# Optimization experiments

Hardware: AMD Instinct MI355X
Metric: run time of the kernel (lower is better)

## Reference

```python
"""Hybrid bidirectional encoder layer (Hymba-style parallel head groups).

One combined input projection feeds two token mixers that read the same
pre-RMSNormed input:
  A) differential attention (4 heads, two softmax maps per head, learned lambda)
  B) windowed grouped-query attention (8 q heads / 2 kv heads, +-128 window,
     learned per-head sink logit), evaluated in banded 128-query blocks.
Both mixers use QK RMS-norm and a shared T5 relative-position bias table
(32 bidirectional log-spaced buckets, one column per attention head).
Their outputs are concatenated and sent through one output projection.
The channel mixer is a gated MLP with a centred depthwise conv (width 3)
on the gate branch before SiLU.

Inputs : x_prompt (BATCH, SEQ, D_MODEL), x_sample (DEC_BATCH, DEC_SEQ, D_MODEL)
Outputs: (y_prompt (BATCH, SEQ, D_MODEL), y_sample (DEC_BATCH, DEC_SEQ, D_MODEL))
"""
import math
import jax, jax.numpy as jnp
from jax import lax

D_MODEL = 1024
BATCH = 8
SEQ = 2048
DEPTH = 1
DEC_BATCH = 16
DEC_SEQ = 2048

HEAD_DIM = 64
DIFF_HEADS = 4
WIN_HEADS = 8
WIN_KV_HEADS = 2
WIN_GROUP = WIN_HEADS // WIN_KV_HEADS
WINDOW = 128
BLOCK = 128
N_BUCKETS = 32
MAX_DISTANCE = 128
N_BIAS_HEADS = DIFF_HEADS + WIN_HEADS
D_FF = 2816
CONV_WIDTH = 3
EPS = 1e-6
NEG_INF = -1e30

DIFF_QK_W = DIFF_HEADS * 2 * HEAD_DIM
DIFF_V_W = DIFF_HEADS * 2 * HEAD_DIM
WIN_Q_W = WIN_HEADS * HEAD_DIM
WIN_KV_W = WIN_KV_HEADS * HEAD_DIM
D_IN = 2 * DIFF_QK_W + DIFF_V_W + WIN_Q_W + 2 * WIN_KV_W
D_MIX = DIFF_V_W + WIN_Q_W
SPLIT_POINTS = (DIFF_QK_W, 2 * DIFF_QK_W, 2 * DIFF_QK_W + DIFF_V_W,
                2 * DIFF_QK_W + DIFF_V_W + WIN_Q_W,
                2 * DIFF_QK_W + DIFF_V_W + WIN_Q_W + WIN_KV_W)


def rms_norm(x, g):
    xf = x.astype(jnp.float32)
    y = xf * lax.rsqrt(jnp.mean(xf * xf, axis=-1, keepdims=True) + EPS)
    return (y * g.astype(jnp.float32)).astype(x.dtype)


def rel_bucket(rel):
    """T5 bidirectional relative-position bucket; rel = key_pos - query_pos."""
    nb = N_BUCKETS // 2
    max_exact = nb // 2
    ret = jnp.where(rel > 0, nb, 0)
    n = jnp.abs(rel)
    nf = jnp.maximum(n, 1).astype(jnp.float32)
    large = max_exact + (jnp.log(nf / max_exact) / math.log(MAX_DISTANCE / max_exact)
                         * (nb - max_exact)).astype(jnp.int32)
    large = jnp.minimum(large, nb - 1)
    return ret + jnp.where(n < max_exact, n, large)


def diff_attention(q, k, v, bias_table, lam):
    """q,k: (B,S,H,2,D) normed; v: (B,S,H,2D). Dense bidirectional, swept in query blocks."""
    B, S = q.shape[0], q.shape[1]
    nb = S // BLOCK
    scale = HEAD_DIM ** -0.5
    table = bias_table[:, :DIFF_HEADS]
    kpos = jnp.arange(S)
    qb = q.reshape(B, nb, BLOCK, DIFF_HEADS, 2, HEAD_DIM).transpose(1, 0, 2, 3, 4, 5)
    lam32 = lam.astype(jnp.float32)

    def one_block(args):
        n, qblk = args
        qpos = n * BLOCK + jnp.arange(BLOCK)
        bias = table[rel_bucket(kpos[None, :] - qpos[:, None])]
        s = jnp.einsum('bqhmd,bkhmd->bhmqk', qblk, k).astype(jnp.float32) * scale
        s = s + bias.transpose(2, 0, 1)[None, :, None].astype(jnp.float32)
        p = jax.nn.softmax(s, axis=-1)
        a = p[:, :, 0] - lam32 * p[:, :, 1]
        return jnp.einsum('bhqk,bkhe->bqhe', a.astype(v.dtype), v)

    out = lax.map(one_block, (jnp.arange(nb), qb))
    return out.transpose(1, 0, 2, 3, 4).reshape(B, S, DIFF_HEADS, 2 * HEAD_DIM)


def window_attention(q, k, v, bias_table, sink):
    """q: (B,S,HQ,D); k,v: (B,S,HKV,D). Banded blocks, +-WINDOW, sink logit per head."""
    B, S = q.shape[0], q.shape[1]
    nb = S // BLOCK
    scale = HEAD_DIM ** -0.5
    qb = q.reshape(B, nb, BLOCK, WIN_KV_HEADS, WIN_GROUP, HEAD_DIM)

    def band(t):
        tp = jnp.pad(t, ((0, 0), (BLOCK, BLOCK), (0, 0), (0, 0)))
        tp = tp.reshape(B, nb + 2, BLOCK, WIN_KV_HEADS, HEAD_DIM)
        return jnp.concatenate([tp[:, :-2], tp[:, 1:-1], tp[:, 2:]], axis=2)

    kb, vb = band(k), band(v)
    qi = jnp.arange(BLOCK)
    kj = jnp.arange(3 * BLOCK) - BLOCK
    rel = kj[None, :] - qi[:, None]
    bias = bias_table[rel_bucket(rel)][..., DIFF_HEADS:]
    bias = bias.transpose(2, 0, 1).reshape(WIN_KV_HEADS, WIN_GROUP, BLOCK, 3 * BLOCK)
    kpos = jnp.arange(nb)[:, None] * BLOCK + kj[None, :]
    valid = ((jnp.abs(rel) <= WINDOW)[None]
             & (kpos >= 0)[:, None, :] & (kpos < S)[:, None, :])
    s = jnp.einsum('bnqhgd,bnkhd->bnhgqk', qb, kb).astype(jnp.float32) * scale
    s = s + bias[None, None].astype(jnp.float32)
    s = jnp.where(valid[None, :, None, None], s, NEG_INF)
    sink_col = jnp.broadcast_to(
        sink.astype(jnp.float32).reshape(1, 1, WIN_KV_HEADS, WIN_GROUP, 1, 1),
        s.shape[:-1] + (1,))
    p = jax.nn.softmax(jnp.concatenate([s, sink_col], axis=-1), axis=-1)[..., :-1]
    out = jnp.einsum('bnhgqk,bnkhd->bnqhgd', p.astype(v.dtype), vb)
    return out.reshape(B, S, WIN_HEADS * HEAD_DIM)


def dwconv_centered(u, w, b):
    """Depthwise conv over positions, width CONV_WIDTH, centred, zero padded. u: (B,S,C)."""
    S = u.shape[1]
    pad = CONV_WIDTH // 2
    up = jnp.pad(u, ((0, 0), (pad, pad), (0, 0)))
    return sum(up[:, i:i + S] * w[i] for i in range(CONV_WIDTH)) + b


def encoder_layer(x, layer_idx, norm_attn_g, w_in, diff_q_norm_g, diff_k_norm_g,
                  diff_lambda_q1, diff_lambda_k1, diff_lambda_q2, diff_lambda_k2,
                  diff_subln_g, win_q_norm_g, win_k_norm_g, win_sink, rel_bias,
                  w_out, norm_ffn_g, w_gate, w_up, conv_w, conv_b, w_down):
    B, S = x.shape[0], x.shape[1]
    h = rms_norm(x, norm_attn_g)
    proj = h @ w_in
    dq, dk, dv, wq, wk, wv = jnp.split(proj, SPLIT_POINTS, axis=-1)

    dq = rms_norm(dq.reshape(B, S, DIFF_HEADS, 2, HEAD_DIM), diff_q_norm_g)
    dk = rms_norm(dk.reshape(B, S, DIFF_HEADS, 2, HEAD_DIM), diff_k_norm_g)
    dv = dv.reshape(B, S, DIFF_HEADS, 2 * HEAD_DIM)
    lam_init = 0.8 - 0.6 * math.exp(-0.3 * layer_idx)
    lam = (jnp.exp(jnp.sum(diff_lambda_q1.astype(jnp.float32) * diff_lambda_k1.astype(jnp.float32)))
           - jnp.exp(jnp.sum(diff_lambda_q2.astype(jnp.float32) * diff_lambda_k2.astype(jnp.float32)))
           + lam_init)
    o_a = diff_attention(dq, dk, dv, rel_bias, lam)
    o_a = (rms_norm(o_a, diff_subln_g) * (1.0 - lam_init)).reshape(B, S, DIFF_V_W)

    wq = rms_norm(wq.reshape(B, S, WIN_HEADS, HEAD_DIM), win_q_norm_g)
    wk = rms_norm(wk.reshape(B, S, WIN_KV_HEADS, HEAD_DIM), win_k_norm_g)
    wv = wv.reshape(B, S, WIN_KV_HEADS, HEAD_DIM)
    o_b = window_attention(wq, wk, wv, rel_bias, win_sink)

    x = x + jnp.concatenate([o_a, o_b], axis=-1) @ w_out

    h = rms_norm(x, norm_ffn_g)
    u = dwconv_centered(h @ w_gate, conv_w, conv_b)
    x = x + (jax.nn.silu(u) * (h @ w_up)) @ w_down
    return x


def setup_inputs(seed: int = 0) -> dict:
    key = jax.random.key(seed)
    ks = jax.random.split(key, 22)
    f32 = jnp.float32

    def nrm(k, shape, scale):
        return jax.random.normal(k, shape, f32) * scale

    def gain(k, shape):
        return 1.0 + 0.05 * jax.random.normal(k, shape, f32)

    return {
        'x_prompt': nrm(ks[0], (BATCH, SEQ, D_MODEL), 1.0),
        'x_sample': nrm(ks[1], (DEC_BATCH, DEC_SEQ, D_MODEL), 1.0),
        'norm_attn_g': gain(ks[2], (DEPTH, D_MODEL)),
        'w_in': nrm(ks[3], (DEPTH, D_MODEL, D_IN), D_MODEL ** -0.5),
        'diff_q_norm_g': gain(ks[4], (DEPTH, HEAD_DIM)),
        'diff_k_norm_g': gain(ks[5], (DEPTH, HEAD_DIM)),
        'diff_lambda_q1': nrm(ks[6], (DEPTH, HEAD_DIM), 0.1),
        'diff_lambda_k1': nrm(ks[7], (DEPTH, HEAD_DIM), 0.1),
        'diff_lambda_q2': nrm(ks[8], (DEPTH, HEAD_DIM), 0.1),
        'diff_lambda_k2': nrm(ks[9], (DEPTH, HEAD_DIM), 0.1),
        'diff_subln_g': gain(ks[10], (DEPTH, 2 * HEAD_DIM)),
        'win_q_norm_g': gain(ks[11], (DEPTH, HEAD_DIM)),
        'win_k_norm_g': gain(ks[12], (DEPTH, HEAD_DIM)),
        'win_sink': nrm(ks[13], (DEPTH, WIN_HEADS), 0.5),
        'rel_bias': nrm(ks[14], (N_BUCKETS, N_BIAS_HEADS), 0.5),
        'w_out': nrm(ks[15], (DEPTH, D_MIX, D_MODEL), D_MIX ** -0.5),
        'norm_ffn_g': gain(ks[16], (DEPTH, D_MODEL)),
        'w_gate': nrm(ks[17], (DEPTH, D_MODEL, D_FF), D_MODEL ** -0.5),
        'w_up': nrm(ks[18], (DEPTH, D_MODEL, D_FF), D_MODEL ** -0.5),
        'conv_w': nrm(ks[19], (DEPTH, CONV_WIDTH, D_FF), CONV_WIDTH ** -0.5),
        'conv_b': nrm(ks[20], (DEPTH, D_FF), 0.02),
        'w_down': nrm(ks[21], (DEPTH, D_FF, D_MODEL), D_FF ** -0.5),
    }


def reference(x_prompt, x_sample, norm_attn_g, w_in, diff_q_norm_g, diff_k_norm_g,
              diff_lambda_q1, diff_lambda_k1, diff_lambda_q2, diff_lambda_k2,
              diff_subln_g, win_q_norm_g, win_k_norm_g, win_sink, rel_bias,
              w_out, norm_ffn_g, w_gate, w_up, conv_w, conv_b, w_down):
    def run(x):
        for l in range(DEPTH):
            x = encoder_layer(
                x, l, norm_attn_g[l], w_in[l], diff_q_norm_g[l], diff_k_norm_g[l],
                diff_lambda_q1[l], diff_lambda_k1[l], diff_lambda_q2[l], diff_lambda_k2[l],
                diff_subln_g[l], win_q_norm_g[l], win_k_norm_g[l], win_sink[l], rel_bias,
                w_out[l], norm_ffn_g[l], w_gate[l], w_up[l], conv_w[l], conv_b[l], w_down[l])
        return x

    y_prompt = run(x_prompt)
    y_sample = run(x_sample)
    return (y_prompt, y_sample)
```

## Files before the change

### kernel.hip

```cpp
#include <hip/hip_runtime.h>
#include <hip/hip_bf16.h>
#include <cstdio>
#include <cstdint>

#ifndef MK_N_LAUNCHES
#define MK_N_LAUNCHES 1
#endif

#define LAS __attribute__((address_space(3)))
#define GAS __attribute__((address_space(1)))
typedef unsigned short bf16_t;
typedef short bf16x8 __attribute__((ext_vector_type(8)));
typedef short s16x4 __attribute__((ext_vector_type(4)));
typedef float f32x2 __attribute__((ext_vector_type(2)));
typedef float f32x4 __attribute__((ext_vector_type(4)));
typedef float f32x16 __attribute__((ext_vector_type(16)));
typedef unsigned u32x2 __attribute__((ext_vector_type(2)));
typedef unsigned u32x4 __attribute__((ext_vector_type(4)));
typedef __bf16 bf16x2_t __attribute__((ext_vector_type(2)));

constexpr int DM = 1024, SEQ = 2048, NSEQ = 24, NTOK = NSEQ * SEQ, TOK_P = 8 * SEQ;
constexpr int DIN = 2304, DFF = 2816;
constexpr int C_DQ = 0, C_DK = 512, C_DV = 1024, C_WQ = 1536, C_WK = 2048, C_WV = 2176;
constexpr int NBH = 12;
constexpr float EPS = 1e-6f, LOG2E = 1.4426950408889634f, QSCALE = 0.125f * LOG2E;
constexpr float LAM_INIT = 0.2f;
constexpr int NWAVES = 8;

__device__ __forceinline__ unsigned cvtpk(float lo, float hi) { f32x2 v = {lo, hi}; bf16x2_t b = __builtin_convertvector(v, bf16x2_t); return __builtin_bit_cast(unsigned, b); }
__device__ __forceinline__ u32x4 pack8(f32x4 a, f32x4 b) { u32x4 w; w.x = cvtpk(a[0], a[1]); w.y = cvtpk(a[2], a[3]); w.z = cvtpk(b[0], b[1]); w.w = cvtpk(b[2], b[3]); return w; }
__device__ __forceinline__ float dot4(f32x4 a) { return (a[0] * a[0] + a[1] * a[1]) + (a[2] * a[2] + a[3] * a[3]); }

namespace pg8 {
constexpr int BM = 256, BK = 64, HALF = 128, HTB = HALF * BK * 2, STAGE_BYTES = 8 * HTB, NXCD = 8, WGM = 8;
__host__ __device__ __forceinline__ int lds_byte(int r, int c) { const int st = (r >> 4) * 2 + (c >> 5), rr = r & 15, cc = c & 31, ob = rr * 64 + cc * 2; return st * 1024 + (ob ^ (((ob >> 9) & 1) << 5)); }
__host__ __device__ __forceinline__ void stage_rc(int b, int& R, int& C) { const int st = b / 1024, sb = b % 1024, swz = sb ^ (((sb >> 9) & 1) << 5); R = (st >> 1) * 16 + swz / 64; C = (st & 1) * 32 + (swz % 64) / 2; }
__host__ __device__ __forceinline__ int perm32(int rho) { const int n = rho >> 4, i = rho & 15; return 8 * (i >> 2) + 4 * n + (i & 3); }

typedef int v4i32_t __attribute__((ext_vector_type(4)));
struct Unit { int pm, pn; };
struct Gemm { const bf16_t* A; const bf16_t* Bt; int K; int arows; };

struct StaticOrder {
    int nM, nN, nwg, G, c, rev;
    __device__ void init(int nM_, int nN_, int G_, int c_, int rev_ = 0) { nM = nM_; nN = nN_; nwg = nM * nN; G = G_; c = c_; rev = rev_; }
    __device__ bool next(int i, Unit& u) const {
        const int nr = (nwg - c + G - 1) / G; if (i >= nr) return false;
        const long L = (long)(rev ? nr - 1 - i : i) * G + c;
        int wgid = (int)L; { const int q = nwg / NXCD, r = nwg % NXCD, xcd = wgid % NXCD, off = wgid / NXCD; wgid = (xcd < r ? xcd * (q + 1) : r * (q + 1) + (xcd - r) * q) + off; }
        const int nig = WGM * nN, gid = wgid / nig, fm = gid * WGM, gsz = (nM - fm) < WGM ? (nM - fm) : WGM;
        u.pm = fm + ((wgid % nig) % gsz); u.pn = (wgid % nig) / gsz; return true;
    }
};


struct EpiProj {
    static constexpr bool PERM = true;
    bf16_t* P; const LAS float* gl;
    __device__ __forceinline__ void pre(const Unit&, int, int) const {}
    __device__ __forceinline__ void operator()(const f32x4 (&acc)[2][2][4][2], const Unit& u, int wr, int wc, int fr, int fq, int lane) const {
        const int gidx = u.pn * 4 + wc;
        int gsel = -1; float sc = 1.f;
        if (gidx < 8) { gsel = 0; sc = QSCALE; } else if (gidx < 16) { gsel = 1; } else if (gidx < 24) { } else if (gidx < 32) { gsel = 2; sc = QSCALE; } else if (gidx < 34) { gsel = 3; }
        const bool nrm = gsel >= 0; const LAS float* gain = gl + (nrm ? gsel : 0) * 64;
        f32x4 gv[2][2];
#pragma unroll
        for (int bj = 0; bj < 2; ++bj)
#pragma unroll
            for (int n = 0; n < 2; ++n) gv[bj][n] = nrm ? *(const LAS f32x4*)(gain + 32 * bj + 8 * fq + 4 * n) * sc : (f32x4){1.f, 1.f, 1.f, 1.f};
        bf16_t* base = P + (size_t)(u.pm * BM + wr * 64 + fr) * DIN + gidx * 64 + 8 * fq;
#pragma unroll
        for (int ai = 0; ai < 2; ++ai)
#pragma unroll
            for (int m = 0; m < 4; ++m) {
                f32x4 v00 = acc[ai][0][m][0], v01 = acc[ai][0][m][1], v10 = acc[ai][1][m][0], v11 = acc[ai][1][m][1];
                float rn = 1.f;
                if (nrm) { float ss = (dot4(v00) + dot4(v01)) + (dot4(v10) + dot4(v11)); ss += __shfl_xor(ss, 16); ss += __shfl_xor(ss, 32); rn = __builtin_amdgcn_rsqf(ss * (1.0f / 64.0f) + EPS); }
                v00 = v00 * rn * gv[0][0]; v01 = v01 * rn * gv[0][1]; v10 = v10 * rn * gv[1][0]; v11 = v11 * rn * gv[1][1];
                bf16_t* rowp = base + (size_t)(ai * HALF + m * 16) * DIN;
                const u32x4 pa = pack8(v00, v01), pb = pack8(v10, v11);
                u32x4 px; px.x = (unsigned)__builtin_amdgcn_mov_dpp((int)pb.x, 0x128, 0xf, 0xf, true); px.y = (unsigned)__builtin_amdgcn_mov_dpp((int)pb.y, 0x128, 0xf, 0xf, true);
                px.z = (unsigned)__builtin_amdgcn_mov_dpp((int)pb.z, 0x128, 0xf, 0xf, true); px.w = (unsigned)__builtin_amdgcn_mov_dpp((int)pb.w, 0x128, 0xf, 0xf, true);
                const bool hi8 = (fr & 8) != 0;
                bf16_t* r1p = base + (size_t)(ai * HALF + m * 16 - (hi8 ? 8 : 0)) * DIN + (hi8 ? 32 : 0);
                bf16_t* r2p = base + (size_t)(ai * HALF + m * 16 + (hi8 ? 0 : 8)) * DIN + (hi8 ? 0 : 32);
                *(u32x4*)(r1p) = hi8 ? px : pa; *(u32x4*)(r2p) = hi8 ? pa : px;
            }
    }
};

struct EpiOut {
    static constexpr bool PERM = true;
    const bf16_t* __restrict__ xb; const float* __restrict__ rms; bf16_t* __restrict__ x1b; float* __restrict__ ssq; LAS float* xl;
    __device__ __forceinline__ void pre(const Unit&, int, int) const {}
    __device__ __forceinline__ void operator()(const f32x4 (&acc)[2][2][4][2], const Unit& u, int wr, int wc, int fr, int fq, int lane) const {
        asm volatile("" : "+v"(fr), "+v"(fq));
        const int rowbase = u.pm * BM;
        const int col0 = u.pn * BM + wc * 64 + 8 * fq;
        const bool hi8 = (fr & 8) != 0;
#pragma unroll
        for (int ai = 0; ai < 2; ++ai) {
            u32x4 xv[4][2]; float rr[4];
#pragma unroll
            for (int m = 0; m < 4; ++m) { const size_t row = (size_t)(rowbase + ai * HALF + wr * 64 + m * 16 + fr);
                rr[m] = rms[row];
#pragma unroll
                for (int bj = 0; bj < 2; ++bj) xv[m][bj] = *(const u32x4*)(xb + row * DM + col0 + bj * 32); }
#pragma unroll
            for (int m = 0; m < 4; ++m) {
                const int rl = ai * HALF + wr * 64 + m * 16 + fr; float s = 0.f; u32x4 pk[2];
#pragma unroll
                for (int bj = 0; bj < 2; ++bj) { const u32x4 w = xv[m][bj];
                    f32x4 x0, x1;
                    x0[0] = __uint_as_float(w.x << 16); x0[1] = __uint_as_float(w.x & 0xffff0000u); x0[2] = __uint_as_float(w.y << 16); x0[3] = __uint_as_float(w.y & 0xffff0000u);
                    x1[0] = __uint_as_float(w.z << 16); x1[1] = __uint_as_float(w.z & 0xffff0000u); x1[2] = __uint_as_float(w.w << 16); x1[3] = __uint_as_float(w.w & 0xffff0000u);
                    const f32x4 o0 = x0 * rr[m] + acc[ai][bj][m][0], o1 = x1 * rr[m] + acc[ai][bj][m][1];
                    pk[bj] = pack8(o0, o1);
                    s += dot4(o0) + dot4(o1); }
                u32x4 px; px.x = (unsigned)__builtin_amdgcn_mov_dpp((int)pk[1].x, 0x128, 0xf, 0xf, true); px.y = (unsigned)__builtin_amdgcn_mov_dpp((int)pk[1].y, 0x128, 0xf, 0xf, true);
                px.z = (unsigned)__builtin_amdgcn_mov_dpp((int)pk[1].z, 0x128, 0xf, 0xf, true); px.w = (unsigned)__builtin_amdgcn_mov_dpp((int)pk[1].w, 0x128, 0xf, 0xf, true);
                bf16_t* r1p = x1b + (size_t)(rowbase + rl - (hi8 ? 8 : 0)) * DM + col0 + (hi8 ? 32 : 0);
                bf16_t* r2p = x1b + (size_t)(rowbase + rl + (hi8 ? 0 : 8)) * DM + col0 + (hi8 ? 0 : 32);
                *(u32x4*)(r1p) = hi8 ? px : pk[0]; *(u32x4*)(r2p) = hi8 ? pk[0] : px;
                s += __shfl_xor(s, 16); s += __shfl_xor(s, 32);
                if (fq == 0) xl[rl * 4 + wc] = s;
            }
        }
        asm volatile("s_waitcnt lgkmcnt(0)" ::: "memory"); __builtin_amdgcn_s_barrier(); asm volatile("" ::: "memory");
        const int t = (wr * 4 + wc) * 64 + lane;
        if (t < 256) { const f32x4 q = *(const LAS f32x4*)(xl + t * 4); ssq[(size_t)(rowbase + t) * 4 + u.pn] = (q[0] + q[1]) + (q[2] + q[3]); }
    }
};

__device__ __forceinline__ float dpp8(float x) { return __builtin_bit_cast(float, __builtin_amdgcn_mov_dpp(__builtin_bit_cast(int, x), 0x128, 0xf, 0xf, true)); }
struct EpiDown {
    static constexpr bool PERM = true;
    const bf16_t* __restrict__ x1b; float* __restrict__ out;
    __device__ __forceinline__ void pre(const Unit&, int, int) const {}
    __device__ __forceinline__ void operator()(const f32x4 (&acc)[2][2][4][2], const Unit& u, int wr, int wc, int fr, int fq, int lane) const {
        const int col0 = u.pn * BM + wc * 32 + 8 * fq; const bool hi8 = (fr & 8) != 0;
        u32x4 w[2][4][2];
#pragma unroll
        for (int ai = 0; ai < 2; ++ai)
#pragma unroll
            for (int m = 0; m < 4; ++m) { const size_t off = (size_t)(u.pm * BM + ai * HALF + wr * 64 + m * 16 + fr) * DM + col0;
#pragma unroll
                for (int bj = 0; bj < 2; ++bj) w[ai][m][bj] = *(const u32x4*)(x1b + off + bj * HALF); }
#pragma unroll
        for (int ai = 0; ai < 2; ++ai)
#pragma unroll
            for (int m = 0; m < 4; ++m) { const size_t off = (size_t)(u.pm * BM + ai * HALF + wr * 64 + m * 16 + fr) * DM + col0;
#pragma unroll
                for (int bj = 0; bj < 2; ++bj) { const u32x4 ww = w[ai][m][bj];
                    f32x4 r0, r1;
                    r0[0] = __uint_as_float(ww.x << 16); r0[1] = __uint_as_float(ww.x & 0xffff0000u); r0[2] = __uint_as_float(ww.y << 16); r0[3] = __uint_as_float(ww.y & 0xffff0000u);
                    r1[0] = __uint_as_float(ww.z << 16); r1[1] = __uint_as_float(ww.z & 0xffff0000u); r1[2] = __uint_as_float(ww.w << 16); r1[3] = __uint_as_float(ww.w & 0xffff0000u);
                    const f32x4 q0 = r0 + acc[ai][bj][m][0], q1 = r1 + acc[ai][bj][m][1];
                    f32x4 qx; qx[0] = dpp8(q1[0]); qx[1] = dpp8(q1[1]); qx[2] = dpp8(q1[2]); qx[3] = dpp8(q1[3]);
// ... 500 lines not shown
#pragma unroll
      for (int t = 0; t < 6; ++t) { const int k0 = kbase + 64 * t; if (k0 >= 0 && k0 < SEQ) { *(LAS bf16x8*)(lds + W_K + t * 8192 + kst) = kreg[t]; *(LAS bf16x8*)(lds + W_V + t * 8192 + vst) = vreg[t]; } }
    }
    __syncthreads();
    const int g = wid >> 1, hq = 4 * kvh + g;
    LAS float* li_l = (LAS float*)(lds + W_WS) + wid * 64;
    const LAS float* tbg = tbw + g * 512;
    const int vbw = (int)(uintptr_t)(lds + W_V) + v_rd_base(lane);
#pragma unroll 1
    for (int jb = 0; jb < 2; ++jb) {
        const int ql = 64 * (wid & 1) + 32 * jb;
        const bf16_t* Qw = P + (rowbase + q0 + ql + r32) * PITCH + C_WQ + hq * 64 + hi * 8;
        bf16x8 qr[4];
#pragma unroll
        for (int d0 = 0; d0 < 4; ++d0) qr[d0] = *(const bf16x8*)(Qw + d0 * 16);
        float l_reg = 0.f;
        f32x16 o[2]; o[0] = f32x16{}; o[1] = f32x16{};
        const int t_lo = ql >> 6;
#pragma unroll 1
        for (int t = t_lo; t < t_lo + 5; ++t) {
            const int k0 = kbase + 64 * t; if (k0 < 0 || k0 >= SEQ) continue;
            const int d_ = 64 * t - 128 - ql;
            const LAS float* t_ = tbg + (d_ + 256 + 4 * hi - r32);
            f32x16 p0, p1;
#pragma unroll
            for (int r = 0; r < 16; ++r) { p0[r] = t_[(r & 3) + 8 * (r >> 2)]; p1[r] = t_[32 + (r & 3) + 8 * (r >> 2)]; }
            qkt64(p0, p1, lds + W_K + t * 8192, qr, r32, hi);
#pragma unroll
            for (int r = 0; r < 16; ++r) { p0[r] = __builtin_amdgcn_exp2f(p0[r]); p1[r] = __builtin_amdgcn_exp2f(p1[r]); }
            bf16x8 pa0, pa1, pa2, pa3;
            {
                float ps = 0;
#pragma unroll
                for (int r = 0; r < 16; ++r) ps += p0[r];
#pragma unroll
                for (int r = 0; r < 16; ++r) ps += p1[r];
                l_reg += ps;
#define PK4(Pv, BASE, OUT) do { unsigned a0 = cvtpk(Pv[BASE + 0], Pv[BASE + 1]), a1 = cvtpk(Pv[BASE + 2], Pv[BASE + 3]);   \
    unsigned b0 = cvtpk(Pv[BASE + 4], Pv[BASE + 5]), b1 = cvtpk(Pv[BASE + 6], Pv[BASE + 7]);                              \
    auto r0 = __builtin_amdgcn_permlane32_swap(a0, b0, false, false); auto r1 = __builtin_amdgcn_permlane32_swap(a1, b1, false, false); \
    u32x4 w = {r0[0], r1[0], r0[1], r1[1]}; OUT = __builtin_bit_cast(bf16x8, w); } while (0)
                PK4(p0, 0, pa0); PK4(p0, 8, pa1); PK4(p1, 0, pa2); PK4(p1, 8, pa3);
#undef PK4
            }
            const int vb = vbw + t * 8192;
            pv_one<2, 0>(o[0], vb, pa0, pa1, pa2, pa3); pv_one<2, 1>(o[1], vb, pa0, pa1, pa2, pa3);
        }
        { auto rr = __builtin_amdgcn_permlane32_swap(__float_as_uint(l_reg), __float_as_uint(l_reg), false, false); l_reg = 1.0f + __uint_as_float(rr[0]) + __uint_as_float(rr[1]); }
        int ln = lane; asm volatile("" : "+v"(ln));
        const int r32e = ln & 31, hie = ln >> 5;
        if (hie == 0) li_l[r32e] = l_reg; asm volatile("s_waitcnt lgkmcnt(0)" ::: "memory");
        float rli[16];
#pragma unroll
        for (int r = 0; r < 16; ++r) rli[r] = __builtin_amdgcn_rcpf(li_l[crow(r, hie)]);
        LAS bf16_t* stg = (LAS bf16_t*)(lds + W_OST + wid * 4096);
#pragma unroll
        for (int r = 0; r < 16; ++r) { const int orow = crow(r, hie);
#pragma unroll
            for (int d0 = 0; d0 < 2; ++d0) stg[orow * 64 + d0 * 32 + r32e] = (bf16_t)(cvtpk(o[d0][r] * rli[r], 0.f) & 0xffffu); }
        asm volatile("s_waitcnt lgkmcnt(0)" ::: "memory");
        bf16_t* Ow = O + (rowbase + q0 + ql + (ln >> 3)) * DM + 512 + hq * 64 + (ln & 7) * 8;
        const LAS bf16_t* sl = stg + (ln >> 3) * 64 + (ln & 7) * 8;
#pragma unroll
        for (int i = 0; i < 4; ++i) { const u32x4 v = *(const LAS u32x4*)(sl + i * 512); *(u32x4*)(Ow + (long)i * 8 * DM) = v; }
        asm volatile("s_waitcnt lgkmcnt(0)" ::: "memory");
    }
    asm volatile("s_waitcnt lgkmcnt(0)" ::: "memory"); __syncthreads();
}
#undef SBAR
#undef KSW
}

constexpr size_t MiB = 1u << 20;
constexpr size_t WS_CTL = 0, CTL_ZERO_BYTES = 64 * 1024;
constexpr size_t WS_W1 = 1 * MiB;
constexpr size_t WS_W2 = WS_W1 + (size_t)DIN * DM * 2;
constexpr size_t WS_W3 = WS_W2 + (size_t)DM * DM * 2;
constexpr size_t WS_W4 = WS_W3 + (size_t)2 * DFF * DM * 2;
constexpr size_t WS_SSQ = 24 * MiB;
constexpr size_t WS_XB = 28 * MiB;
constexpr size_t WS_RSTD1 = 27 * MiB;
constexpr size_t WS_FA = 25 * MiB;
constexpr size_t WS_X1Q = WS_XB;
constexpr int CW_WMAX = 8192;
constexpr size_t WS_OB = 340 * MiB;
constexpr size_t WS_PROJ = 124 * MiB;
constexpr size_t WS_X1B = 125 * MiB;
constexpr size_t WS_ACT = 222 * MiB;
constexpr size_t WS_END = WS_ACT + (size_t)NTOK * DFF * 2;
static_assert(CW_WMAX * 4 + 2 * DFF * 4 <= CTL_ZERO_BYTES && WS_SSQ + (size_t)NTOK * 16 <= WS_FA && WS_FA + (size_t)NTOK * 4 <= WS_RSTD1, "d_ws map");
static_assert(WS_W4 + (size_t)DM * DFF * 2 <= WS_SSQ && WS_SSQ + (size_t)NTOK * 64 <= WS_XB && WS_XB + (size_t)NTOK * DM * 2 <= WS_PROJ, "d_ws map");
static_assert(WS_X1B + (size_t)(NTOK + 256) * DM * 2 <= WS_ACT && WS_PROJ + (size_t)NTOK * DIN * 2 <= WS_OB && WS_OB + (size_t)NTOK * DM * 2 <= WS_END && WS_SSQ + (size_t)NTOK * 16 <= WS_RSTD1 && WS_RSTD1 + (size_t)NTOK * 4 <= WS_XB, "d_ws map");
constexpr int CW_BAR = 1024;

constexpr int RING_BYTES = 131072, EPX_OFF = RING_BYTES, LDS_BYTES = 163840, MISC_OFF = LDS_BYTES - 512;
static_assert(att::D_END <= MISC_OFF && att::W_END <= MISC_OFF && EPX_OFF + 22528 <= MISC_OFF, "LDS map");

typedef GAS unsigned gu32;
#define RLX_AGENT __ATOMIC_RELAXED, __HIP_MEMORY_SCOPE_AGENT
#define LDS_WAIT() asm volatile("s_waitcnt lgkmcnt(0)" ::: "memory")

#define XB_TMO      128
#define XB_XCNT(j)  (256  + 64 * (j))
#define XB_XSUB(j)  (1280 + 64 * (j))
#define XB_XGEN(j)  (2304 + 64 * (j))
#define XB_TOP      3328
#define XB_TOPGEN   3392
#define XCD_BAR_WORDS 3456
#define XB_SPIN_CAP (1u << 22)
__device__ __forceinline__ unsigned xb_ld(unsigned* p)              { return __hip_atomic_load(p, __ATOMIC_RELAXED, __HIP_MEMORY_SCOPE_AGENT); }
__device__ __forceinline__ unsigned xb_add(unsigned* p, unsigned v) { return __hip_atomic_fetch_add(p, v, __ATOMIC_RELAXED, __HIP_MEMORY_SCOPE_AGENT); }
__device__ __forceinline__ unsigned xb_xcc_id() { return (unsigned)__builtin_amdgcn_s_getreg((3 << 11) | 20) & 0xFu; }
#define XB_SPIN(cond, bar) do { unsigned _sp = 0; while (cond) { __builtin_amdgcn_s_sleep(1); \
    if ((++_sp & 255u) == 0u) { if (xb_ld(&(bar)[XB_TMO])) break; if (_sp > XB_SPIN_CAP) { atomicAdd(&(bar)[XB_TMO], 1u); break; } } } } while (0)
struct XcdBarrier { unsigned* bar; unsigned x; volatile LAS unsigned* st; };
__device__ __forceinline__ XcdBarrier xcd_barrier_post(unsigned* bar, volatile LAS unsigned* st) {
    XcdBarrier b; b.bar = bar; b.x = xb_xcc_id(); b.st = st;
    if (threadIdx.x == 0) (void)xb_add(&bar[XB_XCNT(b.x)], 1u);
    return b;
}
__device__ __forceinline__ void xcd_barrier_complete(unsigned* bar, unsigned x, unsigned& nloc, unsigned& nx) {
    const unsigned G = gridDim.x * gridDim.y * gridDim.z;
    unsigned sum, cnt, mine, sp = 0u;
    for (;;) {
        sum = 0u; cnt = 0u; mine = 0u;
#pragma unroll
        for (unsigned j = 0; j < 16; ++j) { const unsigned c = xb_ld(&bar[XB_XCNT(j)]); sum += c; cnt += (c > 0u) ? 1u : 0u; mine = (j == x) ? c : mine; }
        if (sum == G) break;
        __builtin_amdgcn_s_sleep(1);
        if ((++sp & 255u) == 0u) { if (xb_ld(&bar[XB_TMO])) break; if (sp > XB_SPIN_CAP) { atomicAdd(&bar[XB_TMO], 1u); break; } }
    }
    nloc = mine > 0u ? mine : 1u; nx = cnt > 0u ? cnt : 1u;
}
__device__ __forceinline__ void xcd_barrier(const XcdBarrier& b) {
    asm volatile("s_waitcnt vmcnt(0)" ::: "memory");
    __syncthreads();
    if (threadIdx.x == 0) {
        unsigned* bar = b.bar;
        __builtin_amdgcn_s_waitcnt(0);
        unsigned nloc = b.st[0], nx = b.st[1];
        if (nloc == 0u) { xcd_barrier_complete(bar, b.x, nloc, nx); b.st[0] = nloc; b.st[1] = nx; }
        const unsigned old = xb_add(&bar[XB_XSUB(b.x)], 1u);
        const unsigned gen = old / nloc;
        if (old + 1u == (gen + 1u) * nloc) {
            __builtin_amdgcn_fence(__ATOMIC_RELEASE, "agent");
            asm volatile("s_waitcnt vmcnt(0)" ::: "memory");
            const unsigned og = xb_add(&bar[XB_TOP], 1u);
            const unsigned tg = og / nx;
            if (og + 1u == (tg + 1u) * nx) xb_add(&bar[XB_TOPGEN], 1u);
            else XB_SPIN(xb_ld(&bar[XB_TOPGEN]) == tg, bar);
            __builtin_amdgcn_fence(__ATOMIC_ACQUIRE, "agent");
            xb_add(&bar[XB_XGEN(b.x)], 1u);
            asm volatile("s_waitcnt vmcnt(0)" ::: "memory");
        } else {
            XB_SPIN(xb_ld(&bar[XB_XGEN(b.x)]) == gen, bar);
            __builtin_amdgcn_fence(__ATOMIC_ACQUIRE, "agent");
            asm volatile("s_waitcnt vmcnt(0)" ::: "memory");
        }
    }
    __syncthreads();
}

__device__ __forceinline__ float wave_sum(float v) {
#pragma unroll
    for (int o = 1; o < 64; o <<= 1) v += __shfl_xor(v, o);
    return v;
}
__device__ __forceinline__ unsigned f2bf(float f) { unsigned u = __builtin_bit_cast(unsigned, f); return (u + 0x7fffu + ((u >> 16) & 1u)) >> 16; }
__device__ __forceinline__ unsigned pk2(float lo, float hi) { return f2bf(lo) | (f2bf(hi) << 16); }
__device__ __forceinline__ void transpose_item(const float* W, int ld, int cbase, int K, int k0, bf16_t* WT, int nrow0, const float* fold, int foldmask, float fscale, int foldlim, LAS float* scr, int lane) {
    float wv[32];
#pragma unroll
    for (int i = 0; i < 32; ++i) wv[i] = W[(size_t)(k0 + 2 * i + (lane >> 5)) * ld + cbase + (lane & 31)];
#pragma unroll
    for (int i = 0; i < 32; ++i) { const int kk = 2 * i + (lane >> 5), k = k0 + kk;
        float f = 1.f; if (fold != nullptr && k < foldlim) f = fold[k & foldmask] * fscale;
        scr[kk * 33 + (lane & 31)] = wv[i] * f; }
    LDS_WAIT(); asm volatile("" ::: "memory");
    const int c = lane & 7;
#pragma unroll
    for (int j = 0; j < 4; ++j) { const int n = (lane >> 3) + 8 * j; const LAS float* s = scr + (8 * c) * 33 + n;
        u32x4 o; o.x = pk2(s[0 * 33], s[1 * 33]); o.y = pk2(s[2 * 33], s[3 * 33]); o.z = pk2(s[4 * 33], s[5 * 33]); o.w = pk2(s[6 * 33], s[7 * 33]);
        *(u32x4*)(WT + (size_t)(nrow0 + n) * K + k0 + 8 * c) = o; }
    LDS_WAIT(); asm volatile("" ::: "memory");
}

__device__ __forceinline__ void absmax_item(const float* W, int ld, int cbase, int k0, unsigned* wmax, const float* fold, int lane) {
    float wv[32];
#pragma unroll
    for (int i = 0; i < 32; ++i) wv[i] = W[(size_t)(k0 + 2 * i + (lane >> 5)) * ld + cbase + (lane & 31)];
    float m = 0.f;
#pragma unroll
    for (int i = 0; i < 32; ++i) m = __builtin_fmaxf(m, __builtin_fabsf(wv[i] * fold[k0 + 2 * i + (lane >> 5)]));
    m = __builtin_fmaxf(m, __shfl_xor(m, 32));
    if (lane < 32) (void)__hip_atomic_fetch_max(wmax + lane, __float_as_uint(m), __ATOMIC_RELAXED, __HIP_MEMORY_SCOPE_AGENT);
}
__device__ __forceinline__ unsigned q4(float a, float b, float c, float d) {
    const unsigned ua = __float_as_uint(a + 12582912.0f), ub = __float_as_uint(b + 12582912.0f), uc = __float_as_uint(c + 12582912.0f), ud = __float_as_uint(d + 12582912.0f);
    return (ua & 0xffu) | ((ub & 0xffu) << 8) | ((uc & 0xffu) << 16) | (ud << 24);
}
__device__ __forceinline__ void quant_item(const float* W, int ld, int cbase, int K, int k0, signed char* WQ, int nrow0, const float* fold, const unsigned* wmax, LAS float* scr, int lane) {
    float wv[32];
#pragma unroll
    for (int i = 0; i < 32; ++i) wv[i] = W[(size_t)(k0 + 2 * i + (lane >> 5)) * ld + cbase + (lane & 31)];
    const float am = __uint_as_float(wmax[lane & 31]); const float inv = am > 0.f ? 127.0f / am : 0.f;
#pragma unroll
    for (int i = 0; i < 32; ++i) { const int kk = 2 * i + (lane >> 5); scr[kk * 33 + (lane & 31)] = wv[i] * fold[k0 + kk] * inv; }
    LDS_WAIT(); asm volatile("" ::: "memory");
    const int n = lane >> 1, c = lane & 1; const LAS float* sp = scr + (32 * c) * 33 + n;
    u32x4 o0, o1;
    o0.x = q4(sp[0 * 33], sp[1 * 33], sp[2 * 33], sp[3 * 33]);     o0.y = q4(sp[4 * 33], sp[5 * 33], sp[6 * 33], sp[7 * 33]);
    o0.z = q4(sp[8 * 33], sp[9 * 33], sp[10 * 33], sp[11 * 33]);   o0.w = q4(sp[12 * 33], sp[13 * 33], sp[14 * 33], sp[15 * 33]);
    o1.x = q4(sp[16 * 33], sp[17 * 33], sp[18 * 33], sp[19 * 33]); o1.y = q4(sp[20 * 33], sp[21 * 33], sp[22 * 33], sp[23 * 33]);
    o1.z = q4(sp[24 * 33], sp[25 * 33], sp[26 * 33], sp[27 * 33]); o1.w = q4(sp[28 * 33], sp[29 * 33], sp[30 * 33], sp[31 * 33]);
    u32x4* dst = (u32x4*)(WQ + (size_t)(nrow0 + n) * K + k0 + 32 * c);
    dst[0] = o0; dst[1] = o1;
    LDS_WAIT(); asm volatile("" ::: "memory");
}

struct Args { const float* in[22]; float* out; unsigned char* ws; int ph_lo, ph_hi, li, pad; };

__global__ void __launch_bounds__(NWAVES * 64, 2) hymba_fwd(Args args) {
    extern __shared__ __attribute__((aligned(16))) unsigned char lds_raw[];
    LAS unsigned char* lds = (LAS unsigned char*)lds_raw;
    volatile LAS unsigned* MISC = (volatile LAS unsigned*)(lds + MISC_OFF);
    const int tid = threadIdx.x, lane = tid & 63, wave = __builtin_amdgcn_readfirstlane(tid >> 6);
    const int G = gridDim.x; const int bx = blockIdx.x; const int vcu = (G % 8 == 0) ? (bx % 8) * (G / 8) + bx / 8 : bx;
    unsigned char* ws = args.ws;
    unsigned* ctl = (unsigned*)(ws + WS_CTL);
    const float* xp = args.in[0]; const float* xs = args.in[1];
    bf16_t* W1 = (bf16_t*)(ws + WS_W1); bf16_t* W2 = (bf16_t*)(ws + WS_W2); bf16_t* W3 = (bf16_t*)(ws + WS_W3); bf16_t* W4 = (bf16_t*)(ws + WS_W4);
    float* SSQ = (float*)(ws + WS_SSQ); bf16_t* XB = (bf16_t*)(ws + WS_XB); bf16_t* PROJ = (bf16_t*)(ws + WS_PROJ); bf16_t* X1B = (bf16_t*)(ws + WS_X1B); bf16_t* ACT = (bf16_t*)(ws + WS_ACT);
    bf16_t* OB = (bf16_t*)(ws + WS_OB); float* RMS1 = (float*)(ws + WS_RSTD1);
    for (int u = tid; u < 128; u += NWAVES * 64) ((LAS unsigned*)(lds + MISC_OFF))[u] = 0u;
    __syncthreads();
    XcdBarrier bar; bar.bar = ctl + CW_BAR + args.li * XCD_BAR_WORDS; bar.x = 0; bar.st = nullptr;
    if (MK_N_LAUNCHES != 6) bar = xcd_barrier_post(ctl + CW_BAR + args.li * XCD_BAR_WORDS, MISC + 8);
    const int lo = args.ph_lo, hi_ph = args.ph_hi;
#ifndef ONLY_PHASE
#define ONLY_PHASE -1
#endif
#define IN(k) ((ONLY_PHASE < 0 || ONLY_PHASE == (k)) && lo <= (k) && (k) < hi_ph)
#define BOTH(k) (IN(k) && IN((k) + 1))
#define GRID_BAR() do { if (MK_N_LAUNCHES != 6) xcd_barrier(bar); } while (0)

    if (IN(0)) {
        LAS float* scr = (LAS float*)(lds + wave * 16384);
        const int gw = vcu * NWAVES + wave, NGW = G * NWAVES;
        constexpr int I1 = (DM / 64) * (DIN / 32), I2 = (DM / 64) * (DM / 32), I3 = (DM / 64) * (2 * DFF / 32), I4 = (DFF / 64) * (DM / 32);
        for (int it = gw; it < I1 + I2 + I3 + I4; it += NGW) {
            int r = it;
            if (r < I1) { const int nblk = DIN / 32, kb = r / nblk, nb = r % nblk, n0 = 32 * nb, pn = n0 >> 8, p = n0 & 255, bj = p >> 7, wc = (p & 127) >> 5;
                transpose_item(args.in[3], DIN, 256 * pn + 64 * wc + 32 * bj, DM, 64 * kb, W1, n0, args.in[2], DM - 1, 1.f, DM, scr, lane); continue; } r -= I1;
            if (r < I2) { const int nblk = DM / 32, kb = r / nblk, nb = r % nblk;
                const int n0 = 32 * nb, pn = n0 >> 8, p = n0 & 255, bj = p >> 7, wc = (p & 127) >> 5;
                transpose_item(args.in[15], DM, 256 * pn + 64 * wc + 32 * bj, DM, 64 * kb, W2, n0, args.in[10], 127, 1.0f - LAM_INIT, 512, scr, lane); continue; } r -= I2;
            if (r < I3) { const int nblk = 2 * DFF / 32, kb = r / nblk, nb = r % nblk, n0 = 32 * nb, pn = n0 >> 8, p = n0 & 255, bj = p >> 7, e0 = p & 127;
                absmax_item(bj ? args.in[18] : args.in[17], DFF, 128 * pn + e0, 64 * kb, ctl + CW_WMAX + n0, args.in[16], lane); continue; } r -= I3;
            { const int nblk = DM / 32, kb = r / nblk, nb = r % nblk;
                transpose_item(args.in[21], DM, 32 * nb, DFF, 64 * kb, W4, 32 * nb, nullptr, 0, 1.f, 0, scr, lane); }
        }
        for (int m = gw; m < NTOK; m += 4 * NGW) {
            f32x4 v[4][4]; float ss[4]; int mr[4];
#pragma unroll
            for (int q = 0; q < 4; ++q) { int mm = m + q * NGW; mr[q] = mm; if (mm >= NTOK) mm = m;
                const float* xr = mm < TOK_P ? xp + (size_t)mm * DM : xs + (size_t)(mm - TOK_P) * DM;
#pragma unroll
                for (int j = 0; j < 4; ++j) v[q][j] = __builtin_nontemporal_load((const f32x4*)xr + 64 * j + lane); }
#pragma unroll
            for (int q = 0; q < 4; ++q) { ss[q] = 0.f;
#pragma unroll
                for (int j = 0; j < 4; ++j) ss[q] += dot4(v[q][j]); }
#pragma unroll
            for (int o = 1; o < 64; o <<= 1) {
#pragma unroll
                for (int q = 0; q < 4; ++q) ss[q] += __shfl_xor(ss[q], o); }
#pragma unroll
            for (int q = 0; q < 4; ++q) if (mr[q] < NTOK) { const float ms = ss[q] * (1.f / DM) + EPS; const float r = __builtin_amdgcn_rsqf(ms);
                if (lane == 0) RMS1[mr[q]] = ms * r;
                u32x2* o8 = (u32x2*)(XB + (size_t)mr[q] * DM) + lane;
#pragma unroll
                for (int j = 0; j < 4; ++j) { u32x2 w; w.x = cvtpk(v[q][j][0] * r, v[q][j][1] * r); w.y = cvtpk(v[q][j][2] * r, v[q][j][3] * r); o8[64 * j] = w; } }
        }
        if (BOTH(0)) GRID_BAR();
    }

    if (IN(1)) {
        pg8::Gemm g{XB, W1, DM, 256}; pg8::StaticOrder S; S.init(NTOK / 256, DIN / 256, G, bx);
        { LAS float* gl = (LAS float*)(lds + EPX_OFF);
          if (tid < 256) { const int v = tid >> 6, d = tid & 63; gl[tid] = (v == 0 ? args.in[4] : v == 1 ? args.in[5] : v == 2 ? args.in[11] : args.in[12])[d]; }
          LDS_WAIT(); __syncthreads(); }
        pg8::EpiProj E{PROJ, (const LAS float*)(lds + EPX_OFF)};
        pg8::gemm_phase<pg8::EpiProj, pg8::StaticOrder>(lds, g, S, E);
        if (BOTH(1)) GRID_BAR();
    }

    if (IN(2)) {
        if (wave == 0) {
            const float a = args.in[6][lane] * args.in[7][lane], b2 = args.in[8][lane] * args.in[9][lane];
            const float sa = wave_sum(a), sb = wave_sum(b2);
            if (lane == 0) ((LAS float*)(lds + MISC_OFF))[16] = __expf(sa) - __expf(sb) + LAM_INIT;
        }
        LDS_WAIT(); __syncthreads();
        const float lam = ((const LAS float*)(lds + MISC_OFF))[16];
        const int per = (768 + G - 1) / G;
#ifndef NO_DIFF
        for (int i = 0; i < per; ++i) { const int u = vcu * per + i; if (u < 768) { const int bh = u >> 3, qb = u & 7;
            att::diff_unit(bh >> 2, bh & 3, qb, PROJ, OB, (LAS char*)lds, lam, args.in[14]); } }
#endif
#ifndef NO_WIN
        for (int i = 0; i < per; ++i) { const int u = vcu * per + i; if (u < 768) { const int bk = u >> 4, qb = u & 15;
            att::win_unit(bk >> 1, bk & 1, qb, PROJ, OB, (LAS char*)lds, args.in[14], args.in[13]); } }
#endif
        if (BOTH(2)) GRID_BAR();
    }

    if (IN(3)) {
        pg8::Gemm g{OB, W2, DM, 256}; pg8::StaticOrder S; S.init(NTOK / 256, DM / 256, G, bx);
        pg8::EpiOut E{XB, RMS1, X1B, SSQ, (LAS float*)(lds + EPX_OFF)};
        pg8::gemm_phase<pg8::EpiOut, pg8::StaticOrder>(lds, g, S, E);
        if (BOTH(3)) GRID_BAR();
    }

    if (IN(4)) {
        signed char* W3Q = (signed char*)(ws + WS_W3); signed char* X1Q = (signed char*)(ws + WS_X1Q); float* FA = (float*)(ws + WS_FA);
        {
            LAS float* scr = (LAS float*)(lds + wave * 16384);
            const int gw = vcu * NWAVES + wave, NGW = G * NWAVES;
            constexpr int I3 = (DM / 64) * (2 * DFF / 32);
            for (int r = gw; r < I3; r += NGW) { const int nblk = 2 * DFF / 32, kb = r / nblk, nb = r % nblk, n0 = 32 * nb, pn = n0 >> 8, p = n0 & 255, bj = p >> 7, e0 = p & 127;
                quant_item(bj ? args.in[18] : args.in[17], DFF, 128 * pn + e0, DM, 64 * kb, W3Q, n0, args.in[16], ctl + CW_WMAX + n0, scr, lane); }
            for (int m = gw; m < NTOK; m += 4 * NGW) {
                u32x4 va[4], vb[4]; int mr[4];
#pragma unroll
                for (int q = 0; q < 4; ++q) { int mm = m + q * NGW; mr[q] = mm; if (mm >= NTOK) mm = m;
                    const u32x4* xr = (const u32x4*)(X1B + (size_t)mm * DM) + 2 * lane; va[q] = xr[0]; vb[q] = xr[1]; }
#pragma unroll
                for (int q = 0; q < 4; ++q) {
                    const unsigned w[8] = {va[q].x, va[q].y, va[q].z, va[q].w, vb[q].x, vb[q].y, vb[q].z, vb[q].w};
                    float f[16]; float am = 0.f;
#pragma unroll
                    for (int j = 0; j < 8; ++j) { f[2 * j] = __uint_as_float(w[j] << 16); f[2 * j + 1] = __uint_as_float(w[j] & 0xffff0000u); am = __builtin_fmaxf(am, __builtin_fmaxf(__builtin_fabsf(f[2 * j]), __builtin_fabsf(f[2 * j + 1]))); }
#pragma unroll
                    for (int o = 1; o < 64; o <<= 1) am = __builtin_fmaxf(am, __shfl_xor(am, o));
                    if (mr[q] < NTOK) { const float inv = am > 0.f ? 127.0f / am : 0.f;
                        u32x4 o; o.x = q4(f[0] * inv, f[1] * inv, f[2] * inv, f[3] * inv); o.y = q4(f[4] * inv, f[5] * inv, f[6] * inv, f[7] * inv);
                        o.z = q4(f[8] * inv, f[9] * inv, f[10] * inv, f[11] * inv); o.w = q4(f[12] * inv, f[13] * inv, f[14] * inv, f[15] * inv);
                        ((u32x4*)(X1Q + (size_t)mr[q] * DM))[lane] = o;
                        if (lane == 0) { const f32x4 qs = *(const f32x4*)(SSQ + (size_t)mr[q] * 4); const float ssum = (qs[0] + qs[1]) + (qs[2] + qs[3]);
                            FA[mr[q]] = __builtin_amdgcn_rsqf(ssum * (1.0f / DM) + EPS) * am * (1.0f / 127.0f); } }
                }
            }
        }
        GRID_BAR();
        pg8::Gemm g{(const bf16_t*)(X1Q - DM), (const bf16_t*)W3Q, DM / 2, 254}; pg8::StaticOrder S; S.init(194, 2 * DFF / 256, G, bx);
        pg8::EpiFfn E{ACT, FA, (const float*)(ctl + CW_WMAX), args.in[19], args.in[20], (LAS float*)(lds + EPX_OFF)};
        pg8::gemm_phase<pg8::EpiFfn, pg8::StaticOrder, true, true, true>(lds, g, S, E);
        if (BOTH(4)) GRID_BAR();
    }

    if (IN(5)) {
        pg8::Gemm g{ACT, W4, DFF, 256}; pg8::StaticOrder S; S.init(NTOK / 256, DM / 256, G, bx, 1);
        pg8::EpiDown E{X1B, args.out};
        pg8::gemm_phase<pg8::EpiDown, pg8::StaticOrder>(lds, g, S, E);
    }
#undef IN
#undef BOTH
#undef GRID_BAR
}

extern "C" void kernel_launch(void* const* d_in, const int* in_sizes, int n_in, void* d_out, int out_size, void* d_ws, size_t ws_size, hipStream_t stream) {
    static int grid = 0;
    if (grid == 0) {
        if (n_in != 22 || in_sizes[0] != TOK_P * DM || in_sizes[1] != (NTOK - TOK_P) * DM || out_size != NTOK * DM || ws_size < WS_END) {
            fprintf(stderr, "kernel_launch: shape mismatch (n_in %d, in0 %d, in1 %d, out %d, ws %zu; need ws >= %zu)\n", n_in, n_in > 0 ? in_sizes[0] : -1, n_in > 1 ? in_sizes[1] : -1, out_size, ws_size, (size_t)WS_END); grid = -1; return; }
        int dev = 0, cus = 0;
// ... 27 lines not shown
```

Baseline: 1.385 ms.

## Quantize input projection GEMM to int8 with per-token and per-column scales

The QKV input projection now runs as an int8 GEMM. The prologue computes a per-token absmax of x and writes int8 activations plus a per-row scale. The W1 weights, with the RMS gain folded in, are quantized to int8 using per-column absmax values, and a counter spin-wait orders the absmax pass before the quantize pass. The epilogue converts the int32 accumulators back with the row and column scales before the existing QK-norm and packing. This halves operand bytes and uses int8 MFMA throughput, at the cost of numerical accuracy and an extra prologue sync.

Result: faster. 1.346 ms (-2.8%).

```diff
diff --git a/kernel.hip b/kernel.hip
--- a/kernel.hip
+++ b/kernel.hip
@@ -56,9 +56,19 @@
 
 struct EpiProj {
     static constexpr bool PERM = true;
-    bf16_t* P; const LAS float* gl;
-    __device__ __forceinline__ void pre(const Unit&, int, int) const {}
+    bf16_t* P; const LAS float* gl; const float* fx; const float* swm;
+    __device__ __forceinline__ void pre(const Unit& u, int wid, int lane_) const {
+        int lane = lane_; asm volatile("" : "+v"(lane));
+        if (wid >= 4) __builtin_amdgcn_global_load_lds((const unsigned*)(fx + u.pm * BM + 64 * (wid - 4) + lane), (LAS unsigned*)((LAS char*)gl + 1024 + (wid - 4) * 256), 4, 0, 0);
+        if (wid == 2) __builtin_amdgcn_global_load_lds((const unsigned*)(swm + u.pn * 256 + lane * 4), (LAS unsigned*)((LAS char*)gl + 2048), 16, 0, 0);
+    }
     __device__ __forceinline__ void operator()(const f32x4 (&acc)[2][2][4][2], const Unit& u, int wr, int wc, int fr, int fq, int lane) const {
+        int fql = fq; asm volatile("" : "+v"(fql));
+        f32x4 csw[2][2];
+#pragma unroll
+        for (int bj = 0; bj < 2; ++bj)
+#pragma unroll
+            for (int n = 0; n < 2; ++n) csw[bj][n] = *(const LAS f32x4*)(gl + 512 + 128 * bj + 32 * wc + 8 * fql + 4 * n) * (1.0f / 127.0f);
         const int gidx = u.pn * 4 + wc;
         int gsel = -1; float sc = 1.f;
         if (gidx < 8) { gsel = 0; sc = QSCALE; } else if (gidx < 16) { gsel = 1; } else if (gidx < 24) { } else if (gidx < 32) { gsel = 2; sc = QSCALE; } else if (gidx < 34) { gsel = 3; }
@@ -73,7 +83,9 @@
         for (int ai = 0; ai < 2; ++ai)
 #pragma unroll
             for (int m = 0; m < 4; ++m) {
-                f32x4 v00 = acc[ai][0][m][0], v01 = acc[ai][0][m][1], v10 = acc[ai][1][m][0], v11 = acc[ai][1][m][1];
+                const float fxr = gl[256 + ai * HALF + wr * 64 + m * 16 + fr];
+                f32x4 v00 = __builtin_convertvector(__builtin_bit_cast(v4i32_t, acc[ai][0][m][0]), f32x4) * (csw[0][0] * fxr), v01 = __builtin_convertvector(__builtin_bit_cast(v4i32_t, acc[ai][0][m][1]), f32x4) * (csw[0][1] * fxr);
+                f32x4 v10 = __builtin_convertvector(__builtin_bit_cast(v4i32_t, acc[ai][1][m][0]), f32x4) * (csw[1][0] * fxr), v11 = __builtin_convertvector(__builtin_bit_cast(v4i32_t, acc[ai][1][m][1]), f32x4) * (csw[1][1] * fxr);
                 float rn = 1.f;
                 if (nrm) { float ss = (dot4(v00) + dot4(v01)) + (dot4(v10) + dot4(v11)); ss += __shfl_xor(ss, 16); ss += __shfl_xor(ss, 32); rn = __builtin_amdgcn_rsqf(ss * (1.0f / 64.0f) + EPS); }
                 v00 = v00 * rn * gv[0][0]; v01 = v01 * rn * gv[0][1]; v10 = v10 * rn * gv[1][0]; v11 = v11 * rn * gv[1][1];
@@ -740,13 +752,17 @@
 constexpr size_t WS_RSTD1 = 27 * MiB;
 constexpr size_t WS_FA = 25 * MiB;
 constexpr size_t WS_X1Q = WS_XB;
+constexpr size_t WS_XQ = 436 * MiB;
+constexpr size_t WS_FX = 26 * MiB;
+constexpr int CW_WMAX1 = 13824, CW_W1CNT = 16200;
 constexpr int CW_WMAX = 8192;
 constexpr size_t WS_OB = 340 * MiB;
 constexpr size_t WS_PROJ = 124 * MiB;
 constexpr size_t WS_X1B = 125 * MiB;
 constexpr size_t WS_ACT = 222 * MiB;
 constexpr size_t WS_END = WS_ACT + (size_t)NTOK * DFF * 2;
-static_assert(CW_WMAX * 4 + 2 * DFF * 4 <= CTL_ZERO_BYTES && WS_SSQ + (size_t)NTOK * 16 <= WS_FA && WS_FA + (size_t)NTOK * 4 <= WS_RSTD1, "d_ws map");
+static_assert(WS_OB + (size_t)NTOK * DM * 2 <= WS_XQ && WS_XQ + (size_t)NTOK * DM <= WS_END && WS_PROJ + (size_t)NTOK * DIN * 2 <= WS_XQ, "d_ws map");
+static_assert(CW_WMAX + 2 * DFF <= CW_WMAX1 && CW_WMAX1 + DIN <= CW_W1CNT && CW_W1CNT * 4 < CTL_ZERO_BYTES && WS_FA + (size_t)NTOK * 4 <= WS_FX && WS_FX + (size_t)NTOK * 4 <= WS_RSTD1 && WS_SSQ + (size_t)NTOK * 16 <= WS_FA && WS_FA + (size_t)NTOK * 4 <= WS_RSTD1, "d_ws map");
 static_assert(WS_W4 + (size_t)DM * DFF * 2 <= WS_SSQ && WS_SSQ + (size_t)NTOK * 64 <= WS_XB && WS_XB + (size_t)NTOK * DM * 2 <= WS_PROJ, "d_ws map");
 static_assert(WS_X1B + (size_t)(NTOK + 256) * DM * 2 <= WS_ACT && WS_PROJ + (size_t)NTOK * DIN * 2 <= WS_OB && WS_OB + (size_t)NTOK * DM * 2 <= WS_END && WS_SSQ + (size_t)NTOK * 16 <= WS_RSTD1 && WS_RSTD1 + (size_t)NTOK * 4 <= WS_XB, "d_ws map");
 constexpr int CW_BAR = 1024;
@@ -861,7 +877,7 @@
     float wv[32];
 #pragma unroll
     for (int i = 0; i < 32; ++i) wv[i] = W[(size_t)(k0 + 2 * i + (lane >> 5)) * ld + cbase + (lane & 31)];
-    const float am = __uint_as_float(wmax[lane & 31]); const float inv = am > 0.f ? 127.0f / am : 0.f;
+    const float am = __uint_as_float(__hip_atomic_load(wmax + (lane & 31), __ATOMIC_RELAXED, __HIP_MEMORY_SCOPE_AGENT)); const float inv = am > 0.f ? 127.0f / am : 0.f;
 #pragma unroll
     for (int i = 0; i < 32; ++i) { const int kk = 2 * i + (lane >> 5); scr[kk * 33 + (lane & 31)] = wv[i] * fold[k0 + kk] * inv; }
     LDS_WAIT(); asm volatile("" ::: "memory");
@@ -890,6 +906,7 @@
     bf16_t* W1 = (bf16_t*)(ws + WS_W1); bf16_t* W2 = (bf16_t*)(ws + WS_W2); bf16_t* W3 = (bf16_t*)(ws + WS_W3); bf16_t* W4 = (bf16_t*)(ws + WS_W4);
     float* SSQ = (float*)(ws + WS_SSQ); bf16_t* XB = (bf16_t*)(ws + WS_XB); bf16_t* PROJ = (bf16_t*)(ws + WS_PROJ); bf16_t* X1B = (bf16_t*)(ws + WS_X1B); bf16_t* ACT = (bf16_t*)(ws + WS_ACT);
     bf16_t* OB = (bf16_t*)(ws + WS_OB); float* RMS1 = (float*)(ws + WS_RSTD1);
+    signed char* XQ = (signed char*)(ws + WS_XQ); float* FX = (float*)(ws + WS_FX); signed char* W1Q = (signed char*)(ws + WS_W1);
     for (int u = tid; u < 128; u += NWAVES * 64) ((LAS unsigned*)(lds + MISC_OFF))[u] = 0u;
     __syncthreads();
     XcdBarrier bar; bar.bar = ctl + CW_BAR + args.li * XCD_BAR_WORDS; bar.x = 0; bar.st = nullptr;
@@ -909,7 +926,8 @@
         for (int it = gw; it < I1 + I2 + I3 + I4; it += NGW) {
             int r = it;
             if (r < I1) { const int nblk = DIN / 32, kb = r / nblk, nb = r % nblk, n0 = 32 * nb, pn = n0 >> 8, p = n0 & 255, bj = p >> 7, wc = (p & 127) >> 5;
-                transpose_item(args.in[3], DIN, 256 * pn + 64 * wc + 32 * bj, DM, 64 * kb, W1, n0, args.in[2], DM - 1, 1.f, DM, scr, lane); continue; } r -= I1;
+                absmax_item(args.in[3], DIN, 256 * pn + 64 * wc + 32 * bj, 64 * kb, ctl + CW_WMAX1 + n0, args.in[2], lane);
+                __builtin_amdgcn_fence(__ATOMIC_RELEASE, "agent"); if (lane == 0) (void)__hip_atomic_fetch_add(ctl + CW_W1CNT, 1u, __ATOMIC_RELAXED, __HIP_MEMORY_SCOPE_AGENT); continue; } r -= I1;
             if (r < I2) { const int nblk = DM / 32, kb = r / nblk, nb = r % nblk;
                 const int n0 = 32 * nb, pn = n0 >> 8, p = n0 & 255, bj = p >> 7, wc = (p & 127) >> 5;
                 transpose_item(args.in[15], DM, 256 * pn + 64 * wc + 32 * bj, DM, 64 * kb, W2, n0, args.in[10], 127, 1.0f - LAM_INIT, 512, scr, lane); continue; } r -= I2;
@@ -933,23 +951,42 @@
             for (int o = 1; o < 64; o <<= 1) {
 #pragma unroll
                 for (int q = 0; q < 4; ++q) ss[q] += __shfl_xor(ss[q], o); }
+            float am[4];
+#pragma unroll
+            for (int q = 0; q < 4; ++q) { float a = 0.f;
+#pragma unroll
+                for (int j = 0; j < 4; ++j) a = __builtin_fmaxf(__builtin_fmaxf(a, __builtin_fmaxf(__builtin_fabsf(v[q][j][0]), __builtin_fabsf(v[q][j][1]))), __builtin_fmaxf(__builtin_fabsf(v[q][j][2]), __builtin_fabsf(v[q][j][3])));
+                am[q] = a; }
+#pragma unroll
+            for (int o = 1; o < 64; o <<= 1) {
+#pragma unroll
+                for (int q = 0; q < 4; ++q) am[q] = __builtin_fmaxf(am[q], __shfl_xor(am[q], o)); }
 #pragma unroll
             for (int q = 0; q < 4; ++q) if (mr[q] < NTOK) { const float ms = ss[q] * (1.f / DM) + EPS; const float r = __builtin_amdgcn_rsqf(ms);
+                { const float inv = am[q] > 0.f ? 127.0f / am[q] : 0.f;
+                  unsigned* oq = (unsigned*)(XQ + (size_t)mr[q] * DM) + lane;
+#pragma unroll
+                  for (int j = 0; j < 4; ++j) oq[64 * j] = q4(v[q][j][0] * inv, v[q][j][1] * inv, v[q][j][2] * inv, v[q][j][3] * inv);
+                  if (lane == 0) FX[mr[q]] = am[q] * r * (1.0f / 127.0f); }
                 if (lane == 0) RMS1[mr[q]] = ms * r;
                 u32x2* o8 = (u32x2*)(XB + (size_t)mr[q] * DM) + lane;
 #pragma unroll
                 for (int j = 0; j < 4; ++j) { u32x2 w; w.x = cvtpk(v[q][j][0] * r, v[q][j][1] * r); w.y = cvtpk(v[q][j][2] * r, v[q][j][3] * r); o8[64 * j] = w; } }
         }
+        { unsigned sp = 0; while (__builtin_amdgcn_readfirstlane(__hip_atomic_load(ctl + CW_W1CNT, __ATOMIC_RELAXED, __HIP_MEMORY_SCOPE_AGENT)) < (unsigned)I1) { __builtin_amdgcn_s_sleep(2); if (++sp > (1u << 22)) break; }
+          __builtin_amdgcn_fence(__ATOMIC_ACQUIRE, "agent"); }
+        for (int r = gw; r < I1; r += NGW) { const int nblk = DIN / 32, kb = r / nblk, nb = r % nblk, n0 = 32 * nb, pn = n0 >> 8, p = n0 & 255, bj = p >> 7, wc = (p & 127) >> 5;
+            quant_item(args.in[3], DIN, 256 * pn + 64 * wc + 32 * bj, DM, 64 * kb, W1Q, n0, args.in[2], ctl + CW_WMAX1 + n0, scr, lane); }
         if (BOTH(0)) GRID_BAR();
     }
 
     if (IN(1)) {
-        pg8::Gemm g{XB, W1, DM, 256}; pg8::StaticOrder S; S.init(NTOK / 256, DIN / 256, G, bx);
+        pg8::Gemm g{(const bf16_t*)XQ, (const bf16_t*)W1Q, DM / 2, 256}; pg8::StaticOrder S; S.init(NTOK / 256, DIN / 256, G, bx);
         { LAS float* gl = (LAS float*)(lds + EPX_OFF);
           if (tid < 256) { const int v = tid >> 6, d = tid & 63; gl[tid] = (v == 0 ? args.in[4] : v == 1 ? args.in[5] : v == 2 ? args.in[11] : args.in[12])[d]; }
           LDS_WAIT(); __syncthreads(); }
-        pg8::EpiProj E{PROJ, (const LAS float*)(lds + EPX_OFF)};
-        pg8::gemm_phase<pg8::EpiProj, pg8::StaticOrder>(lds, g, S, E);
+        pg8::EpiProj E{PROJ, (const LAS float*)(lds + EPX_OFF), FX, (const float*)(ctl + CW_WMAX1)};
+        pg8::gemm_phase<pg8::EpiProj, pg8::StaticOrder, true, true, true>(lds, g, S, E);
         if (BOTH(1)) GRID_BAR();
     }
 
```
